# Kernel optimization log

Hardware: AMD Instinct MI355X
Metric: run time of the kernel (lower is better)

The kernel has to match this reference:

```python
import jax, jax.numpy as jnp
from jax import lax
import numpy as np

D_MODEL = 1024
BATCH = 4
SEQ = 4096
DEPTH = 1

NSA_HEADS = 16
NSA_KV_GROUPS = 2
NSA_HEADS_PER_GROUP = NSA_HEADS // NSA_KV_GROUPS
NSA_HEAD_DIM = 64
CMP_BLOCK = 32
CMP_STRIDE = 16
CMP_HIDDEN = 256
SLC_BLOCK = 64
SLC_TOPN = 16
WINDOW = 512
Q_BLOCK = 128
ROPE_THETA = 500000.0
ROPE_DIM = NSA_HEAD_DIM // 4
FORCED_SCORE = 1.0e4

RET_HEADS = 8
RET_KEY_DIM = 64
RET_VAL_DIM = 128
RET_CHUNK = 128
RET_ROPE_THETA = 10000.0

D_FF = 2816
EPS = 1e-6
GN_EPS = 1e-5
NEG_INF = -1e30

NSA_Q_W = NSA_HEADS * NSA_HEAD_DIM
NSA_KV_W = NSA_KV_GROUPS * NSA_HEAD_DIM
NSA_GATE_W = 3 * NSA_HEADS
RET_QK_W = RET_HEADS * RET_KEY_DIM
RET_V_W = RET_HEADS * RET_VAL_DIM
IN_WIDTHS = (NSA_Q_W, NSA_KV_W, NSA_KV_W, NSA_KV_W, NSA_KV_W, NSA_KV_W, NSA_KV_W,
             NSA_GATE_W, RET_QK_W, RET_QK_W, RET_V_W, RET_V_W, 2 * D_MODEL)
D_IN = sum(IN_WIDTHS)


def _rmsnorm(x, g):
    xf = x.astype(jnp.float32)
    y = xf * lax.rsqrt(jnp.mean(xf * xf, axis=-1, keepdims=True) + EPS)
    return (y * g.astype(jnp.float32)).astype(x.dtype)


def _swiglu(x, w_gate, w_up, w_down):
    return (jax.nn.silu(x @ w_gate) * (x @ w_up)) @ w_down


def _rope(x, pos, rot_dim, theta):
    half = rot_dim // 2
    freqs = theta ** (-(jnp.arange(half, dtype=jnp.float32) * 2.0 / rot_dim))
    ang = pos.astype(jnp.float32)[:, None] * freqs[None, :]
    cos = jnp.cos(ang).astype(x.dtype)
    sin = jnp.sin(ang).astype(x.dtype)
    x1 = x[..., :half]
    x2 = x[..., half:rot_dim]
    return jnp.concatenate([x1 * cos - x2 * sin, x2 * cos + x1 * sin, x[..., rot_dim:]], axis=-1)


def _masked_softmax(s, mask):
    s = jnp.where(mask, s.astype(jnp.float32), NEG_INF)
    m = jnp.max(s, axis=-1, keepdims=True)
    p = jnp.where(mask, jnp.exp(s - m), 0.0)
    return p / jnp.maximum(jnp.sum(p, axis=-1, keepdims=True), 1e-20)


def _nsa(q, k_cmp, v_cmp, k_slc, v_slc, k_win, v_win, gates, pos_emb, ck_w1, ck_w2, cv_w1, cv_w2):
    B, G, Hg, S, dh = q.shape
    scale = dh ** -0.5
    pos = jnp.arange(S)
    q = _rope(q, pos, ROPE_DIM, ROPE_THETA)
    k_slc = _rope(k_slc, pos, ROPE_DIM, ROPE_THETA)
    k_win = _rope(k_win, pos, ROPE_DIM, ROPE_THETA)

    n_cmp = (S - CMP_BLOCK) // CMP_STRIDE + 1
    cmp_start = jnp.arange(n_cmp) * CMP_STRIDE
    cmp_end = cmp_start + CMP_BLOCK - 1
    cmp_idx = cmp_start[:, None] + jnp.arange(CMP_BLOCK)[None, :]

    def compress(tok, w1, w2):
        blk = tok[:, :, cmp_idx] + pos_emb
        blk = blk.reshape(B, G, n_cmp, CMP_BLOCK * dh)
        return jax.nn.gelu(blk @ w1) @ w2

    kc = _rope(compress(k_cmp, ck_w1, ck_w2), cmp_end, ROPE_DIM, ROPE_THETA)
    vc = compress(v_cmp, cv_w1, cv_w2)

    n_slc = S // SLC_BLOCK
    s_start = jnp.arange(n_slc) * SLC_BLOCK
    overlap = jnp.clip(jnp.minimum(cmp_start[:, None] + CMP_BLOCK, s_start[None, :] + SLC_BLOCK)
                       - jnp.maximum(cmp_start[:, None], s_start[None, :]), 0, None)
    cmp_to_slc = overlap.astype(jnp.float32) / CMP_BLOCK
    top_n = min(SLC_TOPN, n_slc)

    k_blocks = k_slc.reshape(B, G, n_slc, SLC_BLOCK, dh)
    v_blocks = v_slc.reshape(B, G, n_slc, SLC_BLOCK, dh)
    k_pad = jnp.pad(k_win, ((0, 0), (0, 0), (WINDOW, 0), (0, 0)))
    v_pad = jnp.pad(v_win, ((0, 0), (0, 0), (WINDOW, 0), (0, 0)))
    b_ix = jnp.arange(B)[:, None, None, None]
    g_ix = jnp.arange(G)[None, :, None, None]
    sb = jnp.arange(n_slc)

    def one_block(c):
        q0 = c * Q_BLOCK
        qc = lax.dynamic_slice_in_dim(q, q0, Q_BLOCK, axis=3)
        gc = lax.dynamic_slice_in_dim(gates, q0, Q_BLOCK, axis=3)
        t = q0 + jnp.arange(Q_BLOCK)

        s_c = jnp.einsum('bghqd,bgnd->bghqn', qc, kc) * scale
        p_c = _masked_softmax(s_c, cmp_end[None, :] <= t[:, None])
        o_c = jnp.einsum('bghqn,bgnd->bghqd', p_c.astype(vc.dtype), vc)

        imp = jnp.einsum('bghqn,ns->bgqs', p_c, cmp_to_slc)
        cur = t // SLC_BLOCK
        forced = (sb[None, :] == 0) | (sb[None, :] == cur[:, None]) | (sb[None, :] == cur[:, None] - 1)
        future = sb[None, :] > cur[:, None]
        imp = jnp.where(forced, FORCED_SCORE, jnp.where(future, -FORCED_SCORE, imp))
        _, sel = lax.top_k(imp, top_n)
        k_sel = k_blocks[b_ix, g_ix, sel]
        v_sel = v_blocks[b_ix, g_ix, sel]
        kpos = sel[..., None] * SLC_BLOCK + jnp.arange(SLC_BLOCK)
        s_s = jnp.einsum('bghqd,bgqnkd->bghqnk', qc, k_sel) * scale
        s_s = s_s.reshape(B, G, Hg, Q_BLOCK, top_n * SLC_BLOCK)
        mask_s = (kpos <= t[:, None, None]).reshape(B, G, 1, Q_BLOCK, top_n * SLC_BLOCK)
        p_s = _masked_softmax(s_s, mask_s).reshape(B, G, Hg, Q_BLOCK, top_n, SLC_BLOCK)
        o_s = jnp.einsum('bghqnk,bgqnkd->bghqd', p_s.astype(v_sel.dtype), v_sel)

        kw = lax.dynamic_slice_in_dim(k_pad, q0, WINDOW + Q_BLOCK, axis=2)
        vw = lax.dynamic_slice_in_dim(v_pad, q0, WINDOW + Q_BLOCK, axis=2)
        wpos = q0 - WINDOW + jnp.arange(WINDOW + Q_BLOCK)
        dist = t[:, None] - wpos[None, :]
        mask_w = (wpos[None, :] >= 0) & (dist >= 0) & (dist < WINDOW)
        s_w = jnp.einsum('bghqd,bgkd->bghqk', qc, kw) * scale
        p_w = _masked_softmax(s_w, mask_w)
        o_w = jnp.einsum('bghqk,bgkd->bghqd', p_w.astype(vw.dtype), vw)

        return gc[..., 0:1] * o_c + gc[..., 1:2] * o_s + gc[..., 2:3] * o_w

    out = lax.map(one_block, jnp.arange(S // Q_BLOCK))
    return out.transpose(1, 0, 4, 2, 3, 5).reshape(B, S, G * Hg * dh)


def _retention(q, k, v, gn_gain):
    B, H, S, dk = q.shape
    dv = v.shape[-1]
    C = RET_CHUNK
    N = S // C
    dt = q.dtype
    pos = jnp.arange(S)
    q = _rope(q, pos, dk, RET_ROPE_THETA) * (dk ** -0.5)
    k = _rope(k, pos, dk, RET_ROPE_THETA)
    log_g = jnp.log(1.0 - 2.0 ** (-5.0 - jnp.arange(H, dtype=jnp.float32)))
    i = jnp.arange(C, dtype=jnp.float32)
    diff = i[:, None] - i[None, :]
    decay = jnp.where(diff >= 0, jnp.exp(jnp.maximum(diff, 0.0) * log_g[:, None, None]), 0.0)
    zeta = jnp.exp((C - 1.0 - i)[None, :] * log_g[:, None])
    xi = jnp.exp((i + 1.0)[None, :] * log_g[:, None])
    g_chunk = jnp.exp(C * log_g)

    qc = q.reshape(B, H, N, C, dk)
    kc = k.reshape(B, H, N, C, dk)
    vc = v.reshape(B, H, N, C, dv)
    inner = jnp.einsum('bhncd,bhnkd->bhnck', qc, kc) * decay[None, :, None].astype(dt)
    o_inner = jnp.einsum('bhnck,bhnke->bhnce', inner, vc)
    kv = jnp.einsum('bhncd,bhnce->nbhde', kc * zeta[None, :, None, :, None].astype(dt), vc)
    kv = kv.astype(jnp.float32)

    def step(R, kv_n):
        return g_chunk[None, :, None, None] * R + kv_n, R

    _, R_prev = lax.scan(step, jnp.zeros((B, H, dk, dv), jnp.float32), kv)
    o_cross = jnp.einsum('bhncd,nbhde->bhnce',
                         (qc * xi[None, :, None, :, None].astype(dt)).astype(jnp.float32), R_prev)
    o = (o_inner.astype(jnp.float32) + o_cross).reshape(B, H, S, dv)
    mu = jnp.mean(o, axis=-1, keepdims=True)
    var = jnp.mean(jnp.square(o - mu), axis=-1, keepdims=True)
    on = (o - mu) * lax.rsqrt(var + GN_EPS) * gn_gain.astype(jnp.float32)[None, :, None, :]
    return on.astype(dt).transpose(0, 2, 1, 3).reshape(B, S, H * dv)


def setup_inputs(seed: int = 0) -> dict:
    key = jax.random.key(seed)
    ks = jax.random.split(key, 24)
    f32 = jnp.float32

    def w(k, shape, fan_in):
        return jax.random.normal(k, shape, f32) * (fan_in ** -0.5)

    def gain(k, shape):
        return 1.0 + 0.02 * jax.random.normal(k, shape, f32)

    L = DEPTH
    return {
        "x": jax.random.normal(ks[0], (BATCH, SEQ, D_MODEL), f32),
        "ffn1_norm": gain(ks[1], (L, D_MODEL)),
        "ffn1_w_gate": w(ks[2], (L, D_MODEL, D_FF), D_MODEL),
        "ffn1_w_up": w(ks[3], (L, D_MODEL, D_FF), D_MODEL),
        "ffn1_w_down": w(ks[4], (L, D_FF, D_MODEL), D_FF),
        "mix_norm": gain(ks[5], (L, D_MODEL)),
        "w_in": w(ks[6], (L, D_MODEL, D_IN), D_MODEL),
        "cmp_pos_emb": 0.1 * jax.random.normal(ks[7], (L, CMP_BLOCK, NSA_HEAD_DIM), f32),
        "cmp_k_w1": w(ks[8], (L, CMP_BLOCK * NSA_HEAD_DIM, CMP_HIDDEN), CMP_BLOCK * NSA_HEAD_DIM),
        "cmp_k_w2": w(ks[9], (L, CMP_HIDDEN, NSA_HEAD_DIM), CMP_HIDDEN),
        "cmp_v_w1": w(ks[10], (L, CMP_BLOCK * NSA_HEAD_DIM, CMP_HIDDEN), CMP_BLOCK * NSA_HEAD_DIM),
        "cmp_v_w2": w(ks[11], (L, CMP_HIDDEN, NSA_HEAD_DIM), CMP_HIDDEN),
        "ret_gn_gain": gain(ks[12], (L, RET_HEADS, RET_VAL_DIM)),
        "w_branch_nsa": w(ks[13], (L, NSA_Q_W, D_MODEL), NSA_Q_W),
        "w_branch_ret": w(ks[14], (L, RET_V_W, D_MODEL), RET_V_W),
        "w_out": w(ks[15], (L, D_MODEL, D_MODEL), D_MODEL),
        "ffn2_norm": gain(ks[16], (L, D_MODEL)),
        "ffn2_w_gate": w(ks[17], (L, D_MODEL, D_FF), D_MODEL),
        "ffn2_w_up": w(ks[18], (L, D_MODEL, D_FF), D_MODEL),
        "ffn2_w_down": w(ks[19], (L, D_FF, D_MODEL), D_FF),
        "final_norm": gain(ks[20], (D_MODEL,)),
    }


def reference(x, ffn1_norm, ffn1_w_gate, ffn1_w_up, ffn1_w_down, mix_norm, w_in,
              cmp_pos_emb, cmp_k_w1, cmp_k_w2, cmp_v_w1, cmp_v_w2, ret_gn_gain,
              w_branch_nsa, w_branch_ret, w_out, ffn2_norm, ffn2_w_gate, ffn2_w_up,
              ffn2_w_down, final_norm):
    B, S, _ = x.shape
    G, Hg, dh = NSA_KV_GROUPS, NSA_HEADS_PER_GROUP, NSA_HEAD_DIM
    split_points = [int(p) for p in np.cumsum(IN_WIDTHS)[:-1]]

    def nsa_heads(t):
        return t.reshape(B, S, G, Hg, dh).transpose(0, 2, 3, 1, 4)

    def nsa_kv(t):
        return t.reshape(B, S, G, dh).transpose(0, 2, 1, 3)

    def ret_heads(t, d):
        return t.reshape(B, S, RET_HEADS, d).transpose(0, 2, 1, 3)

    for layer in range(DEPTH):
        h = _rmsnorm(x, ffn1_norm[layer])
        x = x + 0.5 * _swiglu(h, ffn1_w_gate[layer], ffn1_w_up[layer], ffn1_w_down[layer])

        h = _rmsnorm(x, mix_norm[layer])
        proj = h @ w_in[layer]
        (q_a, kc_a, vc_a, ks_a, vs_a, kw_a, vw_a, g_a,
         q_r, k_r, v_r, g_r, g_merge) = jnp.split(proj, split_points, axis=-1)

        nsa_gates = jax.nn.sigmoid(g_a.reshape(B, S, G, Hg, 3).transpose(0, 2, 3, 1, 4))
        a_out = _nsa(nsa_heads(q_a), nsa_kv(kc_a), nsa_kv(vc_a), nsa_kv(ks_a), nsa_kv(vs_a),
                     nsa_kv(kw_a), nsa_kv(vw_a), nsa_gates, cmp_pos_emb[layer],
                     cmp_k_w1[layer], cmp_k_w2[layer], cmp_v_w1[layer], cmp_v_w2[layer])
# ... rest of the reference not shown
```

## Files before the change

kernel.hip:

```cpp
#include <hip/hip_runtime.h>
#include <hip/hip_cooperative_groups.h>
#include <cstdio>
#include <cstdint>
namespace cg = cooperative_groups;

#define LAS __attribute__((address_space(3)))
#define DI __device__ __forceinline__
typedef unsigned short bf16_t;
typedef short bf16x8 __attribute__((ext_vector_type(8)));
typedef short s16x4 __attribute__((ext_vector_type(4)));
typedef float f32x4 __attribute__((ext_vector_type(4)));
typedef float f32x16 __attribute__((ext_vector_type(16)));
typedef unsigned u32x4 __attribute__((ext_vector_type(4)));
typedef unsigned u32x2 __attribute__((ext_vector_type(2)));

constexpr int T = 16384, SEQ = 4096, DM = 1024, FF = 2816, DIN = 6960;
constexpr float EPS = 1e-6f, GN_EPS = 1e-5f;
constexpr float C2 = 0.125f * 1.4426950408889634f;

constexpr size_t MiB = 1u << 20, KiB = 1u << 10;
constexpr size_t WS_SS1 = 0, WS_SS2 = 64 * KiB, WS_SS3 = 128 * KiB, WS_CBIAS = 192 * KiB;
constexpr size_t WS_BAR = 208 * KiB;
constexpr size_t WS_COSN = 256 * KiB, WS_SINN = 384 * KiB, WS_COSR = 512 * KiB, WS_SINR = 1024 * KiB;
constexpr size_t WS_KC = 1536 * KiB, WS_VC = 1792 * KiB;
// ... 93 lines not shown
    for (int a = 0; a < 2; ++a)
#pragma unroll
        for (int b = 0; b < 2; ++b)
#pragma unroll
            for (int m = 0; m < 4; ++m)
#pragma unroll
                for (int n = 0; n < 2; ++n) acc[a][b][m][n] = (f32x4){0.f, 0.f, 0.f, 0.f};
    bf16x8 At[4][2], B0[2][2], B1[2][2];
    const char* cA = (const char*)g.A + (size_t)cur.pm * tstepA; const char* cB = (const char*)g.Bt + (size_t)cur.pn * tstepB;
    PG8_STAGE(PG8_SB(0, 0), cB, voffB); PG8_STAGE(PG8_SB(0, 1), cB + hstepB, voffB); PG8_STAGE(PG8_SA(0, 0), cA, voffA); PG8_STAGE(PG8_SA(0, 1), cA + hstepA, voffA);
    if (wr == 1) PG8_BAR;
    PG8_WAIT_V(2); PG8_BAR;
    PG8_STAGE(PG8_SB(1, 0), cB + kstep, voffB); PG8_STAGE(PG8_SA(1, 0), cA + kstep, voffA); PG8_STAGE(PG8_SB(1, 1), cB + hstepB + kstep, voffB);
    PG8_WAIT_V(6); PG8_BAR;
    for (;;) {
        const bool has_next = S.next(ui + 1, nxt);
        const char* nA = has_next ? (const char*)g.A + (size_t)nxt.pm * tstepA : cA; const char* nB = has_next ? (const char*)g.Bt + (size_t)nxt.pn * tstepB : cB;
        for (int t = 0; t < nt; t += 2) {
            const bool last = (t == nt - 2);
            const char* a1 = cA + (size_t)(t + 1) * kstep;
            const char* a2 = last ? nA : cA + (size_t)(t + 2) * kstep; const char* b2 = last ? nB : cB + (size_t)(t + 2) * kstep;
            const char* a3 = a2 + kstep; const char* b3 = b2 + kstep;
            PG8_LDB(B0, 0, 0); PG8_LDB(B1, 0, 1); PG8_SCHED; PG8_LDA(At, 0, 0); PG8_STAGE(PG8_SA(1, 1), a1 + hstepA, voffA);
            PG8_WAIT_V(8); PG8_WAIT_L(0); PG8_BAR; PG8_MMA(0, 0, At, B0); PG8_MMA(0, 1, At, B1); PG8_BAR; PG8_SCHED;
            PG8_LDA(At, 0, 1); PG8_STAGE(PG8_SB(0, 0), b2, voffB); PG8_STAGE(PG8_SB(0, 1), b2 + hstepB, voffB); PG8_STAGE(PG8_SA(0, 0), a2, voffA);
            PG8_WAIT_V(8); PG8_WAIT_L(0); PG8_BAR; PG8_MMA(1, 0, At, B0); PG8_MMA(1, 1, At, B1); PG8_BAR; PG8_SCHED;
            PG8_LDB(B0, 1, 0); PG8_LDB(B1, 1, 1); PG8_SCHED; PG8_LDA(At, 1, 0); PG8_STAGE(PG8_SA(0, 1), a2 + hstepA, voffA);
            PG8_WAIT_V(8); PG8_WAIT_L(0); PG8_BAR; PG8_MMA(0, 0, At, B0); PG8_MMA(0, 1, At, B1); PG8_BAR; PG8_SCHED;
            PG8_LDA(At, 1, 1); PG8_STAGE(PG8_SB(1, 0), b3, voffB); PG8_STAGE(PG8_SB(1, 1), b3 + hstepB, voffB); PG8_STAGE(PG8_SA(1, 0), a3, voffA);
            PG8_WAIT_V(8); PG8_WAIT_L(0); PG8_BAR; PG8_MMA(1, 0, At, B0); PG8_MMA(1, 1, At, B1); PG8_BAR; PG8_SCHED;
        }
        if (wr == 0) PG8_BAR;
        E(acc, cur, wr, wc, fr, fq);
        if (!has_next) break;
#pragma unroll
        for (int a = 0; a < 2; ++a)
#pragma unroll
            for (int b = 0; b < 2; ++b)
#pragma unroll
                for (int m = 0; m < 4; ++m)
#pragma unroll
                    for (int n = 0; n < 2; ++n) acc[a][b][m][n] = (f32x4){0.f, 0.f, 0.f, 0.f};
        cur = nxt; cA = nA; cB = nB; ++ui;
        if (wr == 1) PG8_BAR;
    }
    PG8_WAIT_V(0);
    PG8_BAR;
#undef PG8_SA
#undef PG8_SB
#undef PG8_STAGE
#undef PG8_LDA
#undef PG8_LDB
#undef PG8_MMA
#undef PG8_WAIT_V
#undef PG8_WAIT_L
#undef PG8_BAR
#undef PG8_SCHED
}
typedef f32x4 Acc[2][2][4][2];
DI void st16(bf16_t* p, f32x4 a, f32x4 b) { u32x4 w; w.x = pk2(a[0], a[1]); w.y = pk2(a[2], a[3]); w.z = pk2(b[0], b[1]); w.w = pk2(b[2], b[3]); *(u32x4*)p = w; }

struct EpiSwiGLU {
    bf16_t* ACT; const float* ss;
    DI void operator()(const Acc& acc, const Unit& u, int wr, int wc, int fr, int fq) const {
        float ssv[8];
#pragma unroll
        for (int i = 0; i < 8; ++i) ssv[i] = ss[u.pm * BM + (i >> 2) * HALF + wr * 64 + (i & 3) * 16 + fr];
        __builtin_amdgcn_sched_barrier(0);
#pragma unroll
        for (int ai = 0; ai < 2; ++ai)
#pragma unroll
            for (int m = 0; m < 4; ++m) {
                const int row = u.pm * BM + ai * HALF + wr * 64 + m * 16 + fr;
                const float rs = rsqrtf(ssv[ai * 4 + m] * (1.f / DM) + EPS);
                f32x4 o[2];
#pragma unroll
                for (int n = 0; n < 2; ++n)
#pragma unroll
                    for (int j = 0; j < 4; ++j) { const float gv = acc[ai][0][m][n][j] * rs, uv = acc[ai][1][m][n][j] * rs; o[n][j] = gv * sigmoidf_(gv) * uv; }
                st16(ACT + (size_t)row * FF + u.pn * 128 + wc * 32 + fq * 8, o[0], o[1]);
            }
    }
};
template <bool WB, bool SS> struct EpiResid {
    const float* xin; float* xout; bf16_t* xb; float* ss; float scale;
    DI void operator()(const Acc& acc, const Unit& u, int wr, int wc, int fr, int fq) const {
#pragma unroll
        for (int ai = 0; ai < 2; ++ai) {
            f32x4 xv[4][2][2];
#pragma unroll
            for (int m = 0; m < 4; ++m)
#pragma unroll
                for (int bj = 0; bj < 2; ++bj) { const size_t off = (size_t)(u.pm * BM + ai * HALF + wr * 64 + m * 16 + fr) * DM + u.pn * BM + bj * HALF + wc * 32 + fq * 8;
                    xv[m][bj][0] = *(const f32x4*)(xin + off); xv[m][bj][1] = *(const f32x4*)(xin + off + 4); }
            __builtin_amdgcn_sched_barrier(0);
#pragma unroll
            for (int m = 0; m < 4; ++m) {
                const int row = u.pm * BM + ai * HALF + wr * 64 + m * 16 + fr;
                float sq = 0.f;
#pragma unroll
                for (int bj = 0; bj < 2; ++bj) {
                    const size_t off = (size_t)row * DM + u.pn * BM + bj * HALF + wc * 32 + fq * 8;
                    f32x4 x0 = xv[m][bj][0], x1 = xv[m][bj][1];
                    x0 = x0 + acc[ai][bj][m][0] * scale; x1 = x1 + acc[ai][bj][m][1] * scale;
                    *(f32x4*)(xout + off) = x0; *(f32x4*)(xout + off + 4) = x1;
                    if (WB) st16(xb + off, x0, x1);
                    if (SS) sq += (x0[0] * x0[0] + x0[1] * x0[1]) + (x0[2] * x0[2] + x0[3] * x0[3]) + (x1[0] * x1[0] + x1[1] * x1[1]) + (x1[2] * x1[2] + x1[3] * x1[3]);
                }
                if (SS) { sq += __shfl_xor(sq, 16); sq += __shfl_xor(sq, 32); if (fq == 0) atomicAdd(ss + row, sq); }
            }
        }
    }
};
struct EpiProj {
    bf16_t *QA, *KV, *QKR, *VR, *GR; const float* ss; const float *cosN, *sinN, *cosR, *sinR;
    DI void operator()(const Acc& acc, const Unit& u, int wr, int wc, int fr, int fq) const {
        const int t = u.pn;
        float ssv[8];
#pragma unroll
        for (int i = 0; i < 8; ++i) ssv[i] = ss[u.pm * BM + (i >> 2) * HALF + wr * 64 + (i & 3) * 16 + fr];
        __builtin_amdgcn_sched_barrier(0);
#pragma unroll
        for (int ai = 0; ai < 2; ++ai)
#pragma unroll
          for (int mp = 0; mp < 2; ++mp) {
            f32x4 csv[2][2], snv[2][2];
            if (t <= 4) { if (fq == 0) {
#pragma unroll
                for (int r2 = 0; r2 < 2; ++r2)
#pragma unroll
                    for (int n = 0; n < 2; ++n) { const int pos2 = (u.pm * BM + ai * HALF + wr * 64 + (2 * mp + r2) * 16 + fr) & (SEQ - 1); csv[r2][n] = *(const f32x4*)(cosN + pos2 * 8 + 4 * n); snv[r2][n] = *(const f32x4*)(sinN + pos2 * 8 + 4 * n); } }
            } else if (t >= 7 && t < 11) {
#pragma unroll
                for (int r2 = 0; r2 < 2; ++r2)
#pragma unroll
                    for (int n = 0; n < 2; ++n) { const int pos2 = (u.pm * BM + ai * HALF + wr * 64 + (2 * mp + r2) * 16 + fr) & (SEQ - 1); csv[r2][n] = *(const f32x4*)(cosR + pos2 * 32 + 8 * fq + 4 * n); snv[r2][n] = *(const f32x4*)(sinR + pos2 * 32 + 8 * fq + 4 * n); }
            }
            __builtin_amdgcn_sched_barrier(0);
#pragma unroll
            for (int r2 = 0; r2 < 2; ++r2) {
                const int m = 2 * mp + r2;
                const int row = u.pm * BM + ai * HALF + wr * 64 + m * 16 + fr;
                const float rs = rsqrtf(ssv[ai * 4 + m] * (1.f / DM) + EPS);
                const int pos = row & (SEQ - 1);
                f32x4 v[2][2];
#pragma unroll
                for (int bj = 0; bj < 2; ++bj)
#pragma unroll
                    for (int n = 0; n < 2; ++n) v[bj][n] = acc[ai][bj][m][n] * rs;
                bf16_t* dst; int c0, c1;
                if (t <= 4) {
                    if (fq == 0) {
#pragma unroll
                        for (int n = 0; n < 2; ++n) { const f32x4 cs = csv[r2][n], sn = snv[r2][n];
                            const f32x4 lo = v[0][n], hi = v[1][n]; v[0][n] = lo * cs - hi * sn; v[1][n] = hi * cs + lo * sn; }
                    }
                    if (t < 4) {
#pragma unroll
                        for (int bj = 0; bj < 2; ++bj)
#pragma unroll
                            for (int n = 0; n < 2; ++n) v[bj][n] = v[bj][n] * C2;
                        dst = QA; c0 = 256 * t + 64 * wc + 8 * fq; c1 = c0 + 32;
                    } else { dst = KV; c0 = 64 * wc + 8 * fq; c1 = c0 + 32; }
                } else if (t >= 7 && t < 11) {
                    const bool isq = t < 9; const int head = 4 * ((t - 7) & 1) + wc; const int c = pos & 127;
                    const float lg = __log2f(1.f - exp2f(-5.f - (float)head));
                    const float f = isq ? 0.125f * exp2f((float)c * lg) : exp2f(-(float)c * lg);
#pragma unroll
                    for (int n = 0; n < 2; ++n) { const f32x4 cs = csv[r2][n], sn = snv[r2][n];
                        const f32x4 lo = v[0][n], hi = v[1][n]; v[0][n] = (lo * cs - hi * sn) * f; v[1][n] = (hi * cs + lo * sn) * f; }
                    dst = QKR; c0 = (isq ? 0 : 512) + 256 * ((t - 7) & 1) + 64 * wc + 8 * fq; c1 = c0 + 32;
                } else {
                    const int cc = 32 * wc + 8 * fq;
                    if (t == 5 || t == 6) { dst = KV; c0 = 256 * (t - 4) + cc; }
                    else if (t < 15) { dst = VR; c0 = 256 * (t - 11) + cc; }
                    else if (t < 19) { dst = GR; c0 = 256 * (t - 15) + cc;
#pragma unroll
                        for (int bj = 0; bj < 2; ++bj)
#pragma unroll
                            for (int n = 0; n < 2; ++n)
#pragma unroll
                                for (int j = 0; j < 4; ++j) { const float x = v[bj][n][j]; v[bj][n][j] = x * sigmoidf_(x); }
                    } else { dst = KV; c0 = 768 + cc;
#pragma unroll
                        for (int bj = 0; bj < 2; ++bj)
#pragma unroll
                            for (int n = 0; n < 2; ++n)
#pragma unroll
                                for (int j = 0; j < 4; ++j) v[bj][n][j] = sigmoidf_(v[bj][n][j]);
// ... 256 lines not shown
            bf16_t* rp = Rp + (size_t)n * 8192 + (size_t)(32 * dvs + r32) * 64 + 32 * wave + 4 * hi;
#pragma unroll
            for (int q = 0; q < 4; ++q) *(u32x2*)(rp + 8 * q) = (u32x2){pk2(R[4 * q], R[4 * q + 1]), pk2(R[4 * q + 2], R[4 * q + 3])};
            const LAS char* kb = (const LAS char*)(lds + buf * 24576) + troff; const LAS char* vb = (const LAS char*)(lds + buf * 24576 + 16384) + troff;
            f32x16 kvn = {};
#pragma unroll
            for (int ks = 0; ks < 8; ++ks) {
                const bf16x8 af = cat8(vtr(kb + (wave * 8 + ks) * 1024), vtr(kb + (wave * 8 + ks) * 1024 + 512));
                const bf16x8 bfv = cat8(vtr(vb + ks * 1024), vtr(vb + ks * 1024 + 512));
                kvn = MFMA32(af, bfv, kvn);
            }
#pragma unroll
            for (int i = 0; i < 16; ++i) R[i] = g128 * R[i] + g127 * kvn[i];
        }
    };
    RS r0, r1, r2, r3;
    __syncthreads();
    gload(r0, 0); gload(r1, 1); gload(r2, 2); gload(r3, 3);
#pragma unroll 1
    for (int n = 0; n < 32; n += 4) { body(r0, n); body(r1, n + 1); body(r2, n + 2); body(r3, n + 3); }
    __syncthreads();
}

constexpr int AT_K = 0, AT_V = 16384, AT_IMP = 32768, AT_SLAB = 64 * 33, AT_SEL = 32768 + 8 * AT_SLAB * 4;
struct TileRegs { u32x4 k, v; };
DI void at_gload(TileRegs& r, const bf16_t* Kb, const bf16_t* Vb, int pitch, int kt, int wave, int lane) {
    r.k = *(const u32x4*)(Kb + (size_t)(kt * 64 + lane) * pitch + wave * 8);
    r.v = *(const u32x4*)(Vb + (size_t)(kt * 64 + 16 * (wave & 3) + (lane >> 2)) * pitch + (wave >> 2) * 32 + (lane & 3) * 8);
}
DI void at_lwrite(const TileRegs& r, LAS unsigned char* lds, int buf, int wave, int lane) {
    *(LAS u32x4*)(lds + AT_K + buf * 8192 + wave * 1024 + lane * 16) = r.k;
    *(LAS u32x4*)(lds + AT_V + buf * 8192 + wave * 1024 + lane * 16) = r.v;
}
DI void at_qk(f32x16& p0, f32x16& p1, const LAS unsigned char* kslot, const bf16x8* qr, const f32x16& cinit, int r32, int hi) {
    const LAS unsigned char* kb = kslot + hi * 1024 + r32 * 16;
#pragma unroll
    for (int d0 = 0; d0 < 4; ++d0) {
        const bf16x8 b0 = *(const LAS bf16x8*)(kb + d0 * 2048), b1 = *(const LAS bf16x8*)(kb + d0 * 2048 + 512);
        if (d0 == 0) { p0 = MFMA32(b0, qr[0], cinit); p1 = MFMA32(b1, qr[0], cinit); }
        else { p0 = MFMA32(b0, qr[d0], p0); p1 = MFMA32(b1, qr[d0], p1); }
    }
}
DI void at_pv(f32x16* o, const LAS unsigned char* vslot, const f32x16& p0, const f32x16& p1, int lane, int hi) {
    const LAS char* vp = (const LAS char*)vslot + ((lane >> 4) & 1) * 32 + (lane & 3) * 8 + (4 * hi + ((lane & 15) >> 2)) * 64;
    const bf16x8 pa[4] = {pack8(p0, 0), pack8(p0, 1), pack8(p1, 0), pack8(p1, 1)};
#pragma unroll
    for (int dt = 0; dt < 2; ++dt)
#pragma unroll
        for (int ks = 0; ks < 4; ++ks) {
            const bf16x8 vf = cat8(vtr(vp + dt * 4096 + ks * 1024), vtr(vp + dt * 4096 + ks * 1024 + 512));
            o[dt] = MFMA32(vf, pa[ks], o[dt]);
        }
}
DI void at_pv2(f32x16* o, const s16x4* vl, const s16x4* vh, const f32x16& p0, const f32x16& p1) {
    const bf16x8 pa[4] = {pack8(p0, 0), pack8(p0, 1), pack8(p1, 0), pack8(p1, 1)};
    __builtin_amdgcn_sched_barrier(0);
#pragma unroll
    for (int ks = 0; ks < 4; ++ks) { o[0] = MFMA32(cat8(vl[ks], vh[ks]), pa[ks], o[0]); o[1] = MFMA32(cat8(vl[4 + ks], vh[4 + ks]), pa[ks], o[1]); }
}
DI float max32(const f32x16& p0, const f32x16& p1) {
    float a = fmaxf(fmaxf(p0[0], p0[1]), p1[0]), b = fmaxf(fmaxf(p0[2], p0[3]), p1[1]); a = fmaxf(fmaxf(a, p1[2]), p1[3]);
#pragma unroll
    for (int i = 4; i < 16; i += 4) { a = fmaxf(fmaxf(a, p0[i]), p0[i + 1]); b = fmaxf(fmaxf(b, p0[i + 2]), p0[i + 3]); a = fmaxf(fmaxf(a, p1[i]), p1[i + 1]); b = fmaxf(fmaxf(b, p1[i + 2]), p1[i + 3]); }
    const float mx = fmaxf(a, b);
    return xmax(mx);
}
DI float sum32(const f32x16& p0, const f32x16& p1) {
    const f32x16 sv = p0 + p1;
    const float a = (sv[0] + sv[1]) + (sv[2] + sv[3]), b = (sv[4] + sv[5]) + (sv[6] + sv[7]), c = (sv[8] + sv[9]) + (sv[10] + sv[11]), d = (sv[12] + sv[13]) + (sv[14] + sv[15]);
    const float t = (a + b) + (c + d);
    return xsum(t);
}
#ifndef PEXP
#define PEXP 7
#endif
template <int MODE, int EXP = 0>
DI void at_loop(LAS unsigned char* lds, const bf16_t* Kb, const bf16_t* Vb, int pitch, int first, int last, const bf16x8* qr, f32x16* o, float& mrun, float& lrun,
                int t0, unsigned long long selm, int tid, int wave, int lane, TileRegs& trA) {
    const int r32 = lane & 31, hi = lane >> 5; const int t = t0 + r32;
    const float NINF = -__builtin_inff(); constexpr float THR = 8.f;
    __syncthreads();
    float cref = -mrun; if (MODE == 1) cref = lrun > 0.f ? -(mrun + __log2f(lrun)) : 0.f;
    float carry = 0.f;
    f32x16 osum = (f32x16){};
    const bf16x8 ones = (bf16x8){16256, 16256, 16256, 16256, 16256, 16256, 16256, 16256};
    auto step = [&](const int kt, TileRegs& tr, const int buf) __attribute__((always_inline)) {
        if (EXP != 3) at_lwrite(tr, lds, buf, wave, lane);
        if (kt + 1 <= last) at_gload(tr, Kb, Vb, pitch, kt + 1, wave, lane);
        if (EXP != 3) __syncthreads();
        f32x16 p0, p1;
        {
            float c = cref; if (MODE == 2) { const bool sel = (selm >> kt) & 1ull; c = sel ? cref : NINF; }
            f32x16 ci;
#pragma unroll
            for (int i = 0; i < 16; ++i) ci[i] = c;
            const LAS unsigned char* kb = lds + AT_K + buf * 8192 + hi * 1024 + r32 * 16;
            bf16x8 kf[8];
#pragma unroll
            for (int d0 = 0; d0 < 4; ++d0) { kf[2 * d0] = *(const LAS bf16x8*)(kb + d0 * 2048); kf[2 * d0 + 1] = *(const LAS bf16x8*)(kb + d0 * 2048 + 512); }
            __builtin_amdgcn_sched_barrier(0);
            if (EXP == 4) { p0 = ci; p1 = ci; p0[0] += __builtin_bit_cast(float, (int)kf[0][0] + (int)kf[7][3]); } else {
            p0 = MFMA32(kf[0], qr[0], ci); p1 = MFMA32(kf[1], qr[0], ci);
#pragma unroll
            for (int d0 = 1; d0 < 4; ++d0) { p0 = MFMA32(kf[2 * d0], qr[d0], p0); p1 = MFMA32(kf[2 * d0 + 1], qr[d0], p1); } }
            __builtin_amdgcn_sched_barrier(0);
        }
        s16x4 vl[8], vh[8];
        if (MODE != 0 && EXP != 2) {
            const LAS char* vp = (const LAS char*)(lds + AT_V + buf * 8192) + ((lane >> 4) & 1) * 32 + (lane & 3) * 8 + (4 * hi + ((lane & 15) >> 2)) * 64;
#pragma unroll
            for (int i = 0; i < 8; ++i) { vl[i] = vtr(vp + (i >> 2) * 4096 + (i & 3) * 1024); vh[i] = vtr(vp + (i >> 2) * 4096 + (i & 3) * 1024 + 512); }
            __builtin_amdgcn_sched_barrier(0);
        }
        if (MODE <= 1) {
            if (16 * (64 * kt + 63) + 31 > t0) {
#pragma unroll
                for (int i = 0; i < 16; ++i) { const int n0 = 64 * kt + crow(i, hi); if (16 * n0 + 31 > t) p0[i] = NINF; if (16 * (n0 + 32) + 31 > t) p1[i] = NINF; }
            }
        } else if (MODE == 2) {
            if (kt == last) {
#pragma unroll
                for (int i = 0; i < 16; ++i) { const int k0 = 64 * kt + crow(i, hi); if (k0 > t) p0[i] = NINF; if (k0 + 32 > t) p1[i] = NINF; }
            }
        } else {
            if (kt == last || 64 * kt + 512 <= t0 + 31) {
#pragma unroll
                for (int i = 0; i < 16; ++i) { const int k0 = 64 * kt + crow(i, hi); if (k0 > t || t - k0 >= 512) p0[i] = NINF; if (k0 + 32 > t || t - k0 - 32 >= 512) p1[i] = NINF; }
            }
        }
        if (MODE == 1) {
#pragma unroll
            for (int i = 0; i < 16; ++i) { p0[i] = __builtin_amdgcn_exp2f(p0[i]); p1[i] = __builtin_amdgcn_exp2f(p1[i]); }
            LAS float* slab = (LAS float*)(lds + AT_IMP) + wave * AT_SLAB + r32;
            float av[2][4], rb[2][4];
#pragma unroll
            for (int hf = 0; hf < 2; ++hf)
#pragma unroll
                for (int gq = 0; gq < 4; ++gq) {
                    const f32x16& x = hf ? p1 : p0;
                    const float bb = 0.5f * x[4 * gq + 3]; av[hf][gq] = x[4 * gq] + x[4 * gq + 1] + x[4 * gq + 2] + bb; rb[hf][gq] = xhalf(bb);
                }
#pragma unroll
            for (int hf = 0; hf < 2; ++hf)
#pragma unroll
                for (int gq = 0; gq < 4; ++gq) {
                    const float prevrb = gq > 0 ? rb[hf][gq - 1] : (hf == 1 ? rb[0][3] : carry);
                    const int s = 16 * kt + 8 * hf + 2 * gq + hi;
                    slab[s * 33] = av[hf][gq] + (hi ? rb[hf][gq] : prevrb);
                }
            carry = rb[1][3];
            at_pv2(o, vl, vh, p0, p1);
        } else {
            const float tm = max32(p0, p1);
            const float lcur = (MODE >= 2) ? osum[0] : lrun;
            const bool mv = (tm > THR) || (lcur == 0.f && tm > NINF);
            if (__any(mv)) {
                const float d = mv ? tm : 0.f;
                const float alpha = (lcur == 0.f) ? 1.f : __builtin_amdgcn_exp2f(-d);
                mrun += d; lrun *= alpha;
                if (MODE >= 2) {
#pragma unroll
                    for (int i = 0; i < 16; ++i) osum[i] *= alpha;
                }
#pragma unroll
                for (int i = 0; i < 16; ++i) { p0[i] -= d; p1[i] -= d; }
                cref = -mrun;
                if (MODE != 0) {
#pragma unroll
                    for (int i = 0; i < 16; ++i) { o[0][i] *= alpha; o[1][i] *= alpha; }
                }
            }
            if (MODE == 0) {
#pragma unroll
                for (int i = 0; i < 16; ++i) { p0[i] = __builtin_amdgcn_exp2f(p0[i]); p1[i] = __builtin_amdgcn_exp2f(p1[i]); }
                lrun += sum32(p0, p1);
            } else {
#pragma unroll
                for (int ks = 0; ks < 4; ++ks) {
                    f32x16& x = (ks < 2) ? p0 : p1; const int r0 = 8 * (ks & 1);
#pragma unroll
                    for (int i = 0; i < 8; ++i) x[r0 + i] = __builtin_amdgcn_exp2f(x[r0 + i]);
                    const bf16x8 pa = pack8(x, ks & 1);
                    o[0] = MFMA32(cat8(vl[ks], vh[ks]), pa, o[0]); o[1] = MFMA32(cat8(vl[4 + ks], vh[4 + ks]), pa, o[1]);
                    osum = MFMA32(ones, pa, osum);
                }
            }
        }
    };
    for (int kt = first; kt <= last; kt += 2) {
        step(kt, trA, 0);
        if (kt + 1 <= last) step(kt + 1, trA, 1);
    }
    if (MODE >= 2) lrun = osum[0];
}
template <bool ADD> DI void nsa_accum(bf16_t* aout, const f32x16* o, float f) {
    u32x2 wv[8];
    if (ADD) {
#pragma unroll
        for (int i = 0; i < 8; ++i) wv[i] = *(const u32x2*)(aout + 32 * (i >> 2) + 8 * (i & 3));
        __builtin_amdgcn_sched_barrier(0);
    }
#pragma unroll
    for (int dt = 0; dt < 2; ++dt)
#pragma unroll
        for (int q = 0; q < 4; ++q) {
            u32x2* p = (u32x2*)(aout + 32 * dt + 8 * q);
            float v0 = f * o[dt][4 * q], v1 = f * o[dt][4 * q + 1], v2 = f * o[dt][4 * q + 2], v3 = f * o[dt][4 * q + 3];
            if (ADD) { const u32x2 w = wv[dt * 4 + q]; v0 += bflo(w.x); v1 += bfhi(w.x); v2 += bflo(w.y); v3 += bfhi(w.y); }
            *p = (u32x2){pk2(v0, v1), pk2(v2, v3)};
        }
}
template <int EXP = 0> DI void nsa_item(const Args& a, LAS unsigned char* lds, int item, int tid, int wave, int lane, bool dry = false) {
    unsigned char* ws = a.ws; const int r32 = lane & 31, hi = lane >> 5;
    const int bg = item >> 7, qt = item & 127, b = bg >> 1, g = bg & 1; const int t0 = qt * 32, cur = t0 >> 6;
    bf16_t* QA = (bf16_t*)(ws + WS_QA); const bf16_t* KV = (const bf16_t*)(ws + WS_KV);
    const size_t tokrow = (size_t)(b * SEQ + t0 + r32) * DM; const int head = g * 8 + wave;
    bf16x8 qr[4];
#pragma unroll
    for (int d0 = 0; d0 < 4; ++d0) qr[d0] = *(const bf16x8*)(QA + tokrow + head * 64 + 16 * d0 + 8 * hi);
    float gate[3];
#pragma unroll
    for (int j = 0; j < 3; ++j) gate[j] = bf2f(KV[tokrow + 768 + head * 3 + j]);
    { LAS float* z = (LAS float*)(lds + AT_IMP) + wave * AT_SLAB;
#pragma unroll
      for (int i = 0; i < 33; ++i) z[lane + 64 * i] = 0.f; }
    f32x16 o[2];
    bf16_t* aout = QA + tokrow + head * 64 + 4 * hi;
    const bf16_t* KC = (const bf16_t*)(ws + WS_KC) + (size_t)bg * 256 * 64; const bf16_t* VC = (const bf16_t*)(ws + WS_VC) + (size_t)bg * 256 * 64;
    const int lastc = (t0 >> 4) >> 6;
    float mrun = 0.f, lrun = 0.f;
    TileRegs tr0;
    at_gload(tr0, KC, VC, 64, 0, wave, lane);
    if (EXP != 7) at_loop<0>(lds, KC, VC, 64, 0, lastc, qr, o, mrun, lrun, t0, 0ull, tid, wave, lane, tr0);
    o[0] = (f32x16){}; o[1] = (f32x16){};
    at_gload(tr0, KC, VC, 64, 0, wave, lane);
    if (EXP != 7 && EXP != 8) at_loop<1>(lds, KC, VC, 64, 0, lastc, qr, o, mrun, lrun, t0, 0ull, tid, wave, lane, tr0);
    const bf16_t* Ks = KV + (size_t)b * SEQ * DM + 64 * g; const bf16_t* Vs = KV + (size_t)b * SEQ * DM + 512 + 64 * g;
    at_gload(tr0, Ks, Vs, DM, 0, wave, lane);
    if (!(dry && a.ph_lo != 12345)) nsa_accum<false>(aout, o, gate[0]);
    __syncthreads();
    if (EXP >= 6) { if (lane == 0) { for (int qi = 0; qi < 4; ++qi) *(LAS unsigned long long*)(lds + AT_SEL + (4 * wave + qi) * 8) = ~0ull; } }
    else {
        const LAS float* imp = (const LAS float*)(lds + AT_IMP);
#pragma unroll 1
        for (int qi = 0; qi < 4; ++qi) {
            const int q = 4 * wave + qi; float v = 0.f;
#pragma unroll
            for (int w = 0; w < 8; ++w) v += imp[w * AT_SLAB + lane * 33 + q];
            const int s = lane;
            if (s == 0 || s == cur || s == cur - 1) v = 1.0e4f; else if (s > cur) v = -1.0e4f;
            typedef unsigned long long u64x2_t __attribute__((ext_vector_type(2)));
            const unsigned vb = __builtin_bit_cast(unsigned, v); const unsigned key = (vb >> 31) ? ~vb : (vb | 0x80000000u);
            const unsigned long long K = ((unsigned long long)key << 32) | (unsigned)(63 - lane);
            LAS unsigned long long* tk = (LAS unsigned long long*)(lds + AT_SEL + 256) + wave * 64;
            tk[lane] = K;
            u64x2_t rr[32];
#pragma unroll
            for (int j = 0; j < 32; ++j) rr[j] = *(const LAS u64x2_t*)(tk + 2 * j);
            int rank = 0;
#pragma unroll
            for (int j = 0; j < 32; ++j) { rank += (rr[j].x > K) ? 1 : 0; rank += (rr[j].y > K) ? 1 : 0; }
            const unsigned long long mk = __ballot(rank < 16 && s <= cur);
            if (lane == 0) *(LAS unsigned long long*)(lds + AT_SEL + q * 8) = mk;
        }
    }
    __syncthreads();
    const unsigned long long selm = *(const LAS unsigned long long*)(lds + AT_SEL + r32 * 8);
    const bf16_t* Kw = KV + (size_t)b * SEQ * DM + 128 + 64 * g; const bf16_t* Vw = KV + (size_t)b * SEQ * DM + 640 + 64 * g;
    const int firstw = t0 >= 511 ? (t0 - 511) >> 6 : 0;
    {
        mrun = 0.f; lrun = 0.f; o[0] = (f32x16){}; o[1] = (f32x16){};
        if (EXP < 5) at_loop<2, EXP>(lds, Ks, Vs, DM, 0, cur, qr, o, mrun, lrun, t0, selm, tid, wave, lane, tr0);
        const float f = gate[1] * (lrun > 0.f ? 1.f / lrun : 0.f);
        at_gload(tr0, Kw, Vw, DM, firstw, wave, lane);
        if (!(dry && a.ph_lo != 12345)) nsa_accum<true>(aout, o, f);
    }
// ... 117 lines not shown
}
DI void xcd_barrier_complete(unsigned* bar, unsigned x, unsigned& nloc, unsigned& nx) {
    const unsigned G = gridDim.x * gridDim.y * gridDim.z;
    unsigned sum, cnt, mine, sp = 0u;
    for (;;) {
        sum = 0u; cnt = 0u; mine = 0u;
#pragma unroll
        for (unsigned j = 0; j < 16; ++j) { const unsigned c = xb_ld(&bar[XB_XCNT(j)]); sum += c; cnt += (c > 0u) ? 1u : 0u; mine = (j == x) ? c : mine; }
        if (sum == G) break;
        __builtin_amdgcn_s_sleep(1);
        if ((++sp & 255u) == 0u) { if (xb_ld(&bar[XB_TMO])) break; if (sp > XB_SPIN_CAP) { atomicAdd(&bar[XB_TMO], 1u); break; } }
    }
    nloc = mine > 0u ? mine : 1u; nx = cnt > 0u ? cnt : 1u;
}
DI void xcd_barrier(const XcdBarrier& b) {
    asm volatile("s_waitcnt vmcnt(0)" ::: "memory");
    __syncthreads();
    if (threadIdx.x == 0) {
        unsigned* bar = b.bar;
        __builtin_amdgcn_s_waitcnt(0);
        unsigned nloc = b.st[0], nx = b.st[1];
        if (nloc == 0u) { xcd_barrier_complete(bar, b.x, nloc, nx); b.st[0] = nloc; b.st[1] = nx; }
        const unsigned old = xb_add(&bar[XB_XSUB(b.x)], 1u);
        const unsigned gen = old / nloc;
        if (old + 1u == (gen + 1u) * nloc) {
            __builtin_amdgcn_fence(__ATOMIC_RELEASE, "agent");
            asm volatile("s_waitcnt vmcnt(0)" ::: "memory");
            const unsigned og = xb_add(&bar[XB_TOP], 1u);
            const unsigned tg = og / nx;
            if (og + 1u == (tg + 1u) * nx) xb_add(&bar[XB_TOPGEN], 1u);
            else XB_SPIN(xb_ld(&bar[XB_TOPGEN]) == tg, bar);
            __builtin_amdgcn_fence(__ATOMIC_ACQUIRE, "agent");
            xb_add(&bar[XB_XGEN(b.x)], 1u);
            asm volatile("s_waitcnt vmcnt(0)" ::: "memory");
        } else {
            XB_SPIN(xb_ld(&bar[XB_XGEN(b.x)]) == gen, bar);
            __builtin_amdgcn_fence(__ATOMIC_ACQUIRE, "agent");
            asm volatile("s_waitcnt vmcnt(0)" ::: "memory");
        }
    }
    __syncthreads();
}

__global__ void __launch_bounds__(512, 2) fwd_mega(Args args) {
    extern __shared__ __attribute__((aligned(16))) unsigned char lds_raw[];
    LAS unsigned char* lds = (LAS unsigned char*)lds_raw;
    cg::grid_group grid = cg::this_grid();
    const int tid = threadIdx.x, lane = tid & 63, wave = __builtin_amdgcn_readfirstlane(tid >> 6);
    const int G = gridDim.x, bx = blockIdx.x;
    const int gw = bx * 8 + wave, NGW = G * 8;
    unsigned char* ws = args.ws;
    const int lo = args.ph_lo, hi_ = args.ph_hi;
#define IN(k) (lo <= (k) && (k) < hi_)
    volatile LAS unsigned* bst = (volatile LAS unsigned*)(lds + LDS_BYTES - 64);
    if (tid < 16) bst[tid] = 0u;
    __syncthreads();
    XcdBarrier xbar = xcd_barrier_post((unsigned*)(ws + WS_BAR), bst);
    if (args.ph_lo == 12345) grid.sync();
#define SEAM(k) do { if (IN(k) && IN((k) + 1)) xcd_barrier(xbar); } while (0)
    float* ss1 = (float*)(ws + WS_SS1); float* ss2 = (float*)(ws + WS_SS2); float* ss3 = (float*)(ws + WS_SS3);
    bf16_t* XB = (bf16_t*)(ws + WS_XB); bf16_t* ACT = (bf16_t*)(ws + WS_ACT);

#ifndef PROBE
#define PROBE 0
#endif
    if (IN(0)) phase_prep(args, lds, gw, NGW, wave, lane);
    if (PROBE == 5) { xcd_barrier(xbar); phase_prep(args, lds, gw, NGW, wave, lane); }
    if (PROBE == 4) { for (int i = 0; i < 10; ++i) xcd_barrier(xbar); }
    SEAM(0);

    if (IN(1)) {
#pragma unroll 1
        for (int rep = 0; rep < (PROBE == 1 ? 2 : 1); ++rep) {
        pg8::Gemm g{XB, (const bf16_t*)(ws + WS_WGU1), DM, DM}; pg8::StaticOrder S; S.init(T, 2 * FF, G, bx);
        pg8::EpiSwiGLU E{ACT, ss1}; pg8::gemm_phase(lds, g, S, E);
        }
        { const int nfull = (22 * 64) % G;
          if (nfull > 0 && nfull < G) { if (bx >= nfull) prep_transposes<1>(args, lds, (bx - nfull) * 8 + wave, (G - nfull) * 8, wave, lane); }
          else prep_transposes<1>(args, lds, gw, NGW, wave, lane); }
    }
    SEAM(1);
    if (IN(2)) {
        pg8::Gemm g{ACT, (const bf16_t*)(ws + WS_WD1), FF, FF}; pg8::StaticOrder S; S.init(T, DM, G, bx);
        pg8::EpiResid<true, true> E{args.in[0], args.out, XB, ss2, 0.5f}; pg8::gemm_phase(lds, g, S, E);
    }
    SEAM(2);
    if (IN(3)) {
        pg8::Gemm g{XB, (const bf16_t*)(ws + WS_WIN), DM, DM}; pg8::StaticOrder S; S.init(T, 5120, G, bx);
        pg8::EpiProj E{(bf16_t*)(ws + WS_QA), (bf16_t*)(ws + WS_KV), (bf16_t*)(ws + WS_QKR), (bf16_t*)(ws + WS_VR), (bf16_t*)(ws + WS_GR), ss2,
                       (const float*)(ws + WS_COSN), (const float*)(ws + WS_SINN), (const float*)(ws + WS_COSR), (const float*)(ws + WS_SINR)};
        pg8::gemm_phase(lds, g, S, E);
    }
    SEAM(3);
    if (IN(4)) {
        if (PROBE == 2) { for (int it = bx; it < 256; it += G) { if (it < 128) compress_item(args, lds, it, tid, wave, lane); else retstate_item(args, lds, it - 128, tid, wave, lane); } }
        for (int it = bx; it < 256; it += G) { if (it < 128) compress_item(args, lds, it, tid, wave, lane); else retstate_item(args, lds, it - 128, tid, wave, lane); }
    }
    SEAM(4);
    if (IN(5)) {
        for (int vc = bx; vc < 256; vc += G) {
            const int bg = vc >> 5, j = vc & 31;
            const int qts[4] = {127 - j, 64 + j, 63 - j, j};
            if (PROBE == 3) {
#pragma unroll 1
                for (int i = 0; i < 4; ++i) nsa_item<PEXP>(args, lds, bg * 128 + qts[i], tid, wave, lane, true);
            }
#pragma unroll 1
            for (int i = 0; i < 4; ++i) nsa_item(args, lds, bg * 128 + qts[i], tid, wave, lane);
            if (PROBE == 6) {
#pragma unroll 1
                for (int i = 0; i < 2; ++i) retout_item(args, lds, vc * 2 + i, tid, wave, lane, true);
            }
#pragma unroll 1
            for (int i = 0; i < 2; ++i) retout_item(args, lds, vc * 2 + i, tid, wave, lane);
        }
    }
    SEAM(5);
    if (IN(6)) {
        { pg8::Gemm g{XB, (const bf16_t*)(ws + WS_WGM), DM, DM}; pg8::GateOrder S; S.S.init(T, DM, G, bx);
          pg8::EpiGate E{(bf16_t*)(ws + WS_GATEA), (bf16_t*)(ws + WS_GATER), ss2}; pg8::gemm_phase(lds, g, S, E); }
        { pg8::Gemm g{(const bf16_t*)(ws + WS_QA), (const bf16_t*)(ws + WS_WN), DM, DM}; pg8::StaticOrder S; S.init(T, DM, G, bx);
          pg8::EpiMix<false> E{(const bf16_t*)(ws + WS_GATEA), (bf16_t*)(ws + WS_MIX)}; pg8::gemm_phase(lds, g, S, E); }
        { pg8::Gemm g{(const bf16_t*)(ws + WS_VR), (const bf16_t*)(ws + WS_WR), DM, DM}; pg8::StaticOrder S; S.init(T, DM, G, bx);
          pg8::EpiMix<true> E{(const bf16_t*)(ws + WS_GATER), (bf16_t*)(ws + WS_MIX)}; pg8::gemm_phase(lds, g, S, E); }
    }
    SEAM(6);
    if (IN(7)) {
        pg8::Gemm g{(const bf16_t*)(ws + WS_MIX), (const bf16_t*)(ws + WS_WO), DM, DM}; pg8::StaticOrder S; S.init(T, DM, G, bx);
        pg8::EpiResid<true, true> E{args.out, args.out, XB, ss3, 1.0f}; pg8::gemm_phase(lds, g, S, E);
    }
    SEAM(7);
    if (IN(8)) {
        pg8::Gemm g{XB, (const bf16_t*)(ws + WS_WGU2), DM, DM}; pg8::StaticOrder S; S.init(T, 2 * FF, G, bx);
        pg8::EpiSwiGLU E{ACT, ss3}; pg8::gemm_phase(lds, g, S, E);
    }
    SEAM(8);
    if (IN(9)) {
        pg8::Gemm g{ACT, (const bf16_t*)(ws + WS_WD2), FF, FF}; pg8::StaticOrder S; S.init(T, DM, G, bx);
        pg8::EpiResid<false, false> E{args.out, args.out, nullptr, nullptr, 0.5f}; pg8::gemm_phase(lds, g, S, E);
    }
    SEAM(9);
    if (IN(10)) {
        const float* gf = args.in[20];
        for (int m0 = gw; m0 < T; m0 += 2 * NGW) {
            const int m1 = (m0 + NGW < T) ? m0 + NGW : m0;
            f32x4* xr0 = (f32x4*)(args.out + (size_t)m0 * DM) + lane; f32x4* xr1 = (f32x4*)(args.out + (size_t)m1 * DM) + lane;
            f32x4 v0[4], v1[4]; float s0 = 0.f, s1 = 0.f;
#pragma unroll
            for (int j = 0; j < 4; ++j) { v0[j] = xr0[64 * j]; v1[j] = xr1[64 * j]; }
#pragma unroll
            for (int j = 0; j < 4; ++j) { s0 += (v0[j].x * v0[j].x + v0[j].y * v0[j].y) + (v0[j].z * v0[j].z + v0[j].w * v0[j].w); s1 += (v1[j].x * v1[j].x + v1[j].y * v1[j].y) + (v1[j].z * v1[j].z + v1[j].w * v1[j].w); }
            const float rs0 = rsqrtf(wave_sum(s0) * (1.f / DM) + EPS), rs1 = rsqrtf(wave_sum(s1) * (1.f / DM) + EPS);
#pragma unroll
            for (int j = 0; j < 4; ++j) { const f32x4 gg = *((const f32x4*)gf + lane + 64 * j); xr0[64 * j] = v0[j] * rs0 * gg; if (m1 != m0) xr1[64 * j] = v1[j] * rs1 * gg; }
        }
    }
#undef IN
#undef SEAM
}

#ifndef N_LAUNCH_SPLIT
#define N_LAUNCH_SPLIT 0
#endif
extern "C" void kernel_launch(void* const* d_in, const int* in_sizes, int n_in, void* d_out, int out_size, void* d_ws, size_t ws_size, hipStream_t stream) {
    static int grid = 0;
    if (grid == 0) {
        int dev = 0, cus = 0, per_cu = 0;
        if (n_in != 21 || ws_size < WS_END) { fprintf(stderr, "kernel_launch: unexpected inputs (n_in %d, ws %zu)\n", n_in, ws_size); grid = -1; return; }
        hipGetDevice(&dev); hipDeviceGetAttribute(&cus, hipDeviceAttributeMultiprocessorCount, dev);
        if (hipFuncSetAttribute((const void*)fwd_mega, hipFuncAttributeMaxDynamicSharedMemorySize, LDS_BYTES) != hipSuccess) { fprintf(stderr, "hipFuncSetAttribute failed\n"); grid = -1; return; }
        if (hipOccupancyMaxActiveBlocksPerMultiprocessor(&per_cu, (const void*)fwd_mega, 512, LDS_BYTES) != hipSuccess || per_cu < 1) { fprintf(stderr, "occupancy query: %d\n", per_cu); per_cu = 1; }
        (void)hipGetLastError();
        grid = cus * 1;
    }
    if (grid < 0) return;
    Args a{};
    for (int i = 0; i < 21; ++i) a.in[i] = (const float*)d_in[i];
    a.out = (float*)d_out; a.ws = (unsigned char*)d_ws;
#if N_LAUNCH_SPLIT
    for (int p = 0; p < 11; ++p) { a.ph_lo = p; a.ph_hi = p + 1; hipLaunchKernelGGL(fwd_mega, dim3(grid), dim3(512), LDS_BYTES, stream, a); }
#else
    a.ph_lo = 0; a.ph_hi = 11;
    if (hipMemsetAsync((char*)d_ws + WS_BAR, 0, XCD_BAR_WORDS * 4, stream) != hipSuccess) { fprintf(stderr, "memset of barrier words failed\n"); return; }
    void* kargs[] = {&a};
    hipError_t e = hipLaunchCooperativeKernel((const void*)fwd_mega, dim3(grid), dim3(512), kargs, LDS_BYTES, stream);
    if (e != hipSuccess) fprintf(stderr, "cooperative launch failed: %s (grid %d)\n", hipGetErrorString(e), grid);
#endif
}
```

Measured before the change: 1.377 ms.

## Carry residual stream in bf16 between phases and compute softmax row sums on VALU

The residual epilogues now read and write the hidden state only as bf16 (XB) in the middle phases, and write fp32 to the output only in the final FFN2 residual. This drops the fp32 residual loads and stores, cutting epilogue memory traffic. In exchange the residual is rounded to bf16 between stages, which loses accuracy. Separately, the attention loop no longer runs an extra MFMA against a ones vector to get softmax row sums; it sums exponentials with VALU adds and a cross-lane reduction instead.

```diff
diff --git a/kernel.hip b/kernel.hip
--- a/kernel.hip
+++ b/kernel.hip
@@ -199,17 +199,18 @@
             }
     }
 };
-template <bool WB, bool SS> struct EpiResid {
-    const float* xin; float* xout; bf16_t* xb; float* ss; float scale;
+template <bool IN16, bool OUT32, bool OUT16, bool SS> struct EpiResid {
+    const float* xin32; const bf16_t* xin16; float* xout; bf16_t* xb; float* ss; float scale;
     DI void operator()(const Acc& acc, const Unit& u, int wr, int wc, int fr, int fq) const {
 #pragma unroll
         for (int ai = 0; ai < 2; ++ai) {
-            f32x4 xv[4][2][2];
+            f32x4 xv[4][2][2]; u32x4 xw[4][2];
 #pragma unroll
             for (int m = 0; m < 4; ++m)
 #pragma unroll
                 for (int bj = 0; bj < 2; ++bj) { const size_t off = (size_t)(u.pm * BM + ai * HALF + wr * 64 + m * 16 + fr) * DM + u.pn * BM + bj * HALF + wc * 32 + fq * 8;
-                    xv[m][bj][0] = *(const f32x4*)(xin + off); xv[m][bj][1] = *(const f32x4*)(xin + off + 4); }
+                    if (IN16) xw[m][bj] = *(const u32x4*)(xin16 + off);
+                    else { xv[m][bj][0] = *(const f32x4*)(xin32 + off); xv[m][bj][1] = *(const f32x4*)(xin32 + off + 4); } }
             __builtin_amdgcn_sched_barrier(0);
 #pragma unroll
             for (int m = 0; m < 4; ++m) {
@@ -218,10 +219,12 @@
 #pragma unroll
                 for (int bj = 0; bj < 2; ++bj) {
                     const size_t off = (size_t)row * DM + u.pn * BM + bj * HALF + wc * 32 + fq * 8;
-                    f32x4 x0 = xv[m][bj][0], x1 = xv[m][bj][1];
+                    f32x4 x0, x1;
+                    if (IN16) { const u32x4 w = xw[m][bj]; x0 = (f32x4){bflo(w.x), bfhi(w.x), bflo(w.y), bfhi(w.y)}; x1 = (f32x4){bflo(w.z), bfhi(w.z), bflo(w.w), bfhi(w.w)}; }
+                    else { x0 = xv[m][bj][0]; x1 = xv[m][bj][1]; }
                     x0 = x0 + acc[ai][bj][m][0] * scale; x1 = x1 + acc[ai][bj][m][1] * scale;
-                    *(f32x4*)(xout + off) = x0; *(f32x4*)(xout + off + 4) = x1;
-                    if (WB) st16(xb + off, x0, x1);
+                    if (OUT32) { *(f32x4*)(xout + off) = x0; *(f32x4*)(xout + off + 4) = x1; }
+                    if (OUT16) st16(xb + off, x0, x1);
                     if (SS) sq += (x0[0] * x0[0] + x0[1] * x0[1]) + (x0[2] * x0[2] + x0[3] * x0[3]) + (x1[0] * x1[0] + x1[1] * x1[1]) + (x1[2] * x1[2] + x1[3] * x1[3]);
                 }
                 if (SS) { sq += __shfl_xor(sq, 16); sq += __shfl_xor(sq, 32); if (fq == 0) atomicAdd(ss + row, sq); }
@@ -644,8 +647,6 @@
     __syncthreads();
     float cref = -mrun; if (MODE == 1) cref = lrun > 0.f ? -(mrun + __log2f(lrun)) : 0.f;
     float carry = 0.f;
-    f32x16 osum = (f32x16){};
-    const bf16x8 ones = (bf16x8){16256, 16256, 16256, 16256, 16256, 16256, 16256, 16256};
     auto step = [&](const int kt, TileRegs& tr, const int buf) __attribute__((always_inline)) {
         if (EXP != 3) at_lwrite(tr, lds, buf, wave, lane);
         if (kt + 1 <= last) at_gload(tr, Kb, Vb, pitch, kt + 1, wave, lane);
@@ -714,16 +715,11 @@
             at_pv2(o, vl, vh, p0, p1);
         } else {
             const float tm = max32(p0, p1);
-            const float lcur = (MODE >= 2) ? osum[0] : lrun;
-            const bool mv = (tm > THR) || (lcur == 0.f && tm > NINF);
+            const bool mv = (tm > THR) || (lrun == 0.f && tm > NINF);
             if (__any(mv)) {
                 const float d = mv ? tm : 0.f;
-                const float alpha = (lcur == 0.f) ? 1.f : __builtin_amdgcn_exp2f(-d);
+                const float alpha = (lrun == 0.f) ? 1.f : __builtin_amdgcn_exp2f(-d);
                 mrun += d; lrun *= alpha;
-                if (MODE >= 2) {
-#pragma unroll
-                    for (int i = 0; i < 16; ++i) osum[i] *= alpha;
-                }
 #pragma unroll
                 for (int i = 0; i < 16; ++i) { p0[i] -= d; p1[i] -= d; }
                 cref = -mrun;
@@ -737,15 +733,17 @@
                 for (int i = 0; i < 16; ++i) { p0[i] = __builtin_amdgcn_exp2f(p0[i]); p1[i] = __builtin_amdgcn_exp2f(p1[i]); }
                 lrun += sum32(p0, p1);
             } else {
+                float ls[4];
 #pragma unroll
                 for (int ks = 0; ks < 4; ++ks) {
                     f32x16& x = (ks < 2) ? p0 : p1; const int r0 = 8 * (ks & 1);
 #pragma unroll
                     for (int i = 0; i < 8; ++i) x[r0 + i] = __builtin_amdgcn_exp2f(x[r0 + i]);
+                    ls[ks] = ((x[r0] + x[r0 + 1]) + (x[r0 + 2] + x[r0 + 3])) + ((x[r0 + 4] + x[r0 + 5]) + (x[r0 + 6] + x[r0 + 7]));
                     const bf16x8 pa = pack8(x, ks & 1);
                     o[0] = MFMA32(cat8(vl[ks], vh[ks]), pa, o[0]); o[1] = MFMA32(cat8(vl[4 + ks], vh[4 + ks]), pa, o[1]);
-                    osum = MFMA32(ones, pa, osum);
                 }
+                lrun += xsum((ls[0] + ls[1]) + (ls[2] + ls[3]));
             }
         }
     };
@@ -753,7 +751,6 @@
         step(kt, trA, 0);
         if (kt + 1 <= last) step(kt + 1, trA, 1);
     }
-    if (MODE >= 2) lrun = osum[0];
 }
 template <bool ADD> DI void nsa_accum(bf16_t* aout, const f32x16* o, float f) {
     u32x2 wv[8];
@@ -1037,7 +1034,7 @@
     SEAM(1);
     if (IN(2)) {
         pg8::Gemm g{ACT, (const bf16_t*)(ws + WS_WD1), FF, FF}; pg8::StaticOrder S; S.init(T, DM, G, bx);
-        pg8::EpiResid<true, true> E{args.in[0], args.out, XB, ss2, 0.5f}; pg8::gemm_phase(lds, g, S, E);
+        pg8::EpiResid<false, false, true, true> E{args.in[0], nullptr, nullptr, XB, ss2, 0.5f}; pg8::gemm_phase(lds, g, S, E);
     }
     SEAM(2);
     if (IN(3)) {
@@ -1082,7 +1079,7 @@
     SEAM(6);
     if (IN(7)) {
         pg8::Gemm g{(const bf16_t*)(ws + WS_MIX), (const bf16_t*)(ws + WS_WO), DM, DM}; pg8::StaticOrder S; S.init(T, DM, G, bx);
-        pg8::EpiResid<true, true> E{args.out, args.out, XB, ss3, 1.0f}; pg8::gemm_phase(lds, g, S, E);
+        pg8::EpiResid<true, false, true, true> E{nullptr, XB, nullptr, XB, ss3, 1.0f}; pg8::gemm_phase(lds, g, S, E);
     }
     SEAM(7);
     if (IN(8)) {
@@ -1092,7 +1089,7 @@
     SEAM(8);
     if (IN(9)) {
         pg8::Gemm g{ACT, (const bf16_t*)(ws + WS_WD2), FF, FF}; pg8::StaticOrder S; S.init(T, DM, G, bx);
-        pg8::EpiResid<false, false> E{args.out, args.out, nullptr, nullptr, 0.5f}; pg8::gemm_phase(lds, g, S, E);
+        pg8::EpiResid<true, true, false, false> E{nullptr, XB, args.out, nullptr, nullptr, 0.5f}; pg8::gemm_phase(lds, g, S, E);
     }
     SEAM(9);
     if (IN(10)) {
```

Result: faster. 1.338 ms (-2.8%).
